# Kernel tuning notes

Measured on AMD Instinct MI355X. Metric: run time of the kernel, lower is better.

The kernel has to match this reference:

```python
"""Hybrid bidirectional encoder block (one layer) applied to two request groups with shared weights.

Inputs:
  x_prompt (BATCH, SEQ, D_MODEL), x_sample (DEC_BATCH, DEC_SEQ, D_MODEL)
  c_prompt (BATCH, D_MODEL), c_sample (DEC_BATCH, D_MODEL)  per-sequence conditioning vectors
  layer weights stacked with a leading DEPTH axis.
Outputs: (y_prompt (BATCH, SEQ, D_MODEL), y_sample (DEC_BATCH, DEC_SEQ, D_MODEL)).

Layer: adaLN(c) modulated pre-RMSNorm -> one combined input projection partitioned into
  mixer A: windowed (+-128) GQA with QK-norm, rotary, per-head sink logit (banded blocks)
  mixer B: bidirectional multi-head latent attention (low-rank q and kv, decoupled rotary key, QK-norm)
  two per-channel sigmoid branch gates
branch outputs projected to D_MODEL, gated sum, one output projection, adaLN gated residual;
then adaLN modulated pre-RMSNorm -> gated MLP with centred depthwise conv (width 3) -> gated residual.
"""
import jax, jax.numpy as jnp
from jax import lax

D_MODEL = 1024
BATCH = 8
SEQ = 4096
DEPTH = 1
DEC_BATCH = 16
DEC_SEQ = 4096

A_HEADS = 8
A_KV_HEADS = 2
A_HEAD_DIM = 64
WINDOW = 128
BLOCK = 128
B_HEADS = 8
Q_LORA = 256
KV_LORA = 128
QK_NOPE = 64
QK_ROPE = 32
V_HEAD = 64
D_FF = 2816
CONV_W = 3
ROPE_THETA = 10000.0
EPS = 1e-6
NEG_INF = -1e30

A_Q = A_HEADS * A_HEAD_DIM
A_KV = A_KV_HEADS * A_HEAD_DIM
B_QK = QK_NOPE + QK_ROPE
IN_SPLITS = (A_Q, A_Q + A_KV, A_Q + 2 * A_KV, A_Q + 2 * A_KV + Q_LORA, A_Q + 2 * A_KV + Q_LORA + KV_LORA, A_Q + 2 * A_KV + Q_LORA + KV_LORA + QK_ROPE, A_Q + 2 * A_KV + Q_LORA + KV_LORA + QK_ROPE + D_MODEL)
IN_TOTAL = A_Q + 2 * A_KV + Q_LORA + KV_LORA + QK_ROPE + 2 * D_MODEL


def _rmsnorm(x, g):
    xf = x.astype(jnp.float32)
    y = xf * lax.rsqrt(jnp.mean(xf * xf, axis=-1, keepdims=True) + EPS)
    return y.astype(x.dtype) * g


def _rope_tables(seq, dim, dtype):
    inv = 1.0 / (ROPE_THETA ** (jnp.arange(0, dim, 2, dtype=jnp.float32) / dim))
    ang = jnp.arange(seq, dtype=jnp.float32)[:, None] * inv[None, :]
    return jnp.cos(ang).astype(dtype), jnp.sin(ang).astype(dtype)


def _apply_rope(x, cos, sin):
    c = cos[:, None, :]
    s = sin[:, None, :]
    x1, x2 = jnp.split(x, 2, axis=-1)
    return jnp.concatenate([x1 * c - x2 * s, x1 * s + x2 * c], axis=-1)


def _band(t):
    b, s, hk, d = t.shape
    nb = s // BLOCK
    tp = jnp.pad(t, ((0, 0), (BLOCK, BLOCK), (0, 0), (0, 0))).reshape(b, nb + 2, BLOCK, hk, d)
    return jnp.concatenate([tp[:, :-2], tp[:, 1:-1], tp[:, 2:]], axis=2)


def _window_attention(q, k, v, sink):
    b, s, h, dh = q.shape
    hkv = k.shape[2]
    grp = h // hkv
    nb = s // BLOCK
    qb = q.reshape(b, nb, BLOCK, hkv, grp, dh)
    kb = _band(k)
    vb = _band(v)
    sc = jnp.einsum('bnqhgd,bnkhd->bnhgqk', qb, kb).astype(jnp.float32) * (dh ** -0.5)
    qpos = jnp.arange(nb)[:, None] * BLOCK + jnp.arange(BLOCK)[None, :]
    kpos = (jnp.arange(nb)[:, None] - 1) * BLOCK + jnp.arange(3 * BLOCK)[None, :]
    valid = ((jnp.abs(qpos[:, :, None] - kpos[:, None, :]) <= WINDOW)
             & (kpos[:, None, :] >= 0) & (kpos[:, None, :] < s))
    sc = jnp.where(valid[None, :, None, None], sc, NEG_INF)
    sk = sink.astype(jnp.float32).reshape(1, 1, hkv, grp, 1, 1)
    m = jnp.maximum(jnp.max(sc, axis=-1, keepdims=True), sk)
    p = jnp.exp(sc - m)
    p = p / (jnp.sum(p, axis=-1, keepdims=True) + jnp.exp(sk - m))
    o = jnp.einsum('bnhgqk,bnkhd->bnqhgd', p.astype(v.dtype), vb)
    return o.reshape(b, s, h * dh)


def _dense_attention_blocks(q, k, v):
    b, s, h, dq = q.shape
    dv = v.shape[-1]
    nb = s // BLOCK
    qb = jnp.moveaxis(q.reshape(b, nb, BLOCK, h, dq), 1, 0)
    scale = dq ** -0.5

    def one_block(qi):
        sc = jnp.einsum('bqhd,bkhd->bhqk', qi, k).astype(jnp.float32) * scale
        p = jax.nn.softmax(sc, axis=-1)
        return jnp.einsum('bhqk,bkhd->bqhd', p.astype(v.dtype), v)

    o = lax.map(one_block, qb)
    return jnp.moveaxis(o, 0, 1).reshape(b, s, h * dv)


def _dwconv(u, w, bias):
    s = u.shape[1]
    half = CONV_W // 2
    up = jnp.pad(u, ((0, 0), (half, half), (0, 0)))
    out = bias
    for j in range(CONV_W):
        out = out + up[:, j:j + s] * w[j]
    return out


def _layer(x, c, w_ada, b_ada, g_attn, w_in, gq_a, gk_a, sink_a, g_cq, w_uq, g_ckv, w_ukv,
           gq_b, gk_b, w_o_a, w_o_b, w_out, g_ffn, w_up, conv_w, conv_b, w_down):
    b, s, _ = x.shape
    mod = jax.nn.silu(c) @ w_ada + b_ada
    sh1, sc1, gt1, sh2, sc2, gt2 = [t[:, None, :] for t in jnp.split(mod, 6, axis=-1)]

    h = _rmsnorm(x, g_attn) * (1 + sc1) + sh1
    z = h @ w_in
    qa, ka, va, cq, ckv, kr, gla, glb = jnp.split(z, IN_SPLITS, axis=-1)

    cos_a, sin_a = _rope_tables(s, A_HEAD_DIM, x.dtype)
    qa = _apply_rope(_rmsnorm(qa.reshape(b, s, A_HEADS, A_HEAD_DIM), gq_a), cos_a, sin_a)
    ka = _apply_rope(_rmsnorm(ka.reshape(b, s, A_KV_HEADS, A_HEAD_DIM), gk_a), cos_a, sin_a)
    va = va.reshape(b, s, A_KV_HEADS, A_HEAD_DIM)
    oa = _window_attention(qa, ka, va, sink_a)

    qb = (_rmsnorm(cq, g_cq) @ w_uq).reshape(b, s, B_HEADS, B_QK)
    kv = (_rmsnorm(ckv, g_ckv) @ w_ukv).reshape(b, s, B_HEADS, QK_NOPE + V_HEAD)
    k_nope = kv[..., :QK_NOPE]
    vb = kv[..., QK_NOPE:]
    kb = jnp.concatenate([k_nope, jnp.broadcast_to(kr[:, :, None, :], (b, s, B_HEADS, QK_ROPE))], axis=-1)
    qb = _rmsnorm(qb, gq_b)
    kb = _rmsnorm(kb, gk_b)
    cos_b, sin_b = _rope_tables(s, QK_ROPE, x.dtype)
    qb = jnp.concatenate([qb[..., :QK_NOPE], _apply_rope(qb[..., QK_NOPE:], cos_b, sin_b)], axis=-1)
    kb = jnp.concatenate([kb[..., :QK_NOPE], _apply_rope(kb[..., QK_NOPE:], cos_b, sin_b)], axis=-1)
    ob = _dense_attention_blocks(qb, kb, vb)

    mix = jax.nn.sigmoid(gla) * (oa @ w_o_a) + jax.nn.sigmoid(glb) * (ob @ w_o_b)
    x = x + gt1 * (mix @ w_out)

    h2 = _rmsnorm(x, g_ffn) * (1 + sc2) + sh2
    u = _dwconv(h2 @ w_up, conv_w, conv_b)
    ua, ug = jnp.split(u, 2, axis=-1)
    x = x + gt2 * ((jax.nn.silu(ug) * ua) @ w_down)
    return x


def setup_inputs(seed: int = 0) -> dict:
    key = jax.random.key(seed)
    ks = jax.random.split(key, 32)
    f32 = jnp.float32

    def nrm(k, shape, fan_in):
        return jax.random.normal(k, shape, f32) * (fan_in ** -0.5)

    def gain(k, shape):
        return 1.0 + 0.1 * jax.random.normal(k, shape, f32)

    def small(k, shape, scale):
        return scale * jax.random.normal(k, shape, f32)

    L = DEPTH
    return {
        'x_prompt': jax.random.normal(ks[0], (BATCH, SEQ, D_MODEL), f32),
        'x_sample': jax.random.normal(ks[1], (DEC_BATCH, DEC_SEQ, D_MODEL), f32),
        'c_prompt': jax.random.normal(ks[2], (BATCH, D_MODEL), f32),
        'c_sample': jax.random.normal(ks[3], (DEC_BATCH, D_MODEL), f32),
        'w_ada': nrm(ks[4], (L, D_MODEL, 6 * D_MODEL), D_MODEL),
        'b_ada': small(ks[5], (L, 6 * D_MODEL), 0.02),
        'g_attn': gain(ks[6], (L, D_MODEL)),
        'w_in': nrm(ks[7], (L, D_MODEL, IN_TOTAL), D_MODEL),
        'gq_a': gain(ks[8], (L, A_HEAD_DIM)),
        'gk_a': gain(ks[9], (L, A_HEAD_DIM)),
        'sink_a': small(ks[10], (L, A_HEADS), 0.5),
        'g_cq': gain(ks[11], (L, Q_LORA)),
        'w_uq': nrm(ks[12], (L, Q_LORA, B_HEADS * B_QK), Q_LORA),
        'g_ckv': gain(ks[13], (L, KV_LORA)),
        'w_ukv': nrm(ks[14], (L, KV_LORA, B_HEADS * (QK_NOPE + V_HEAD)), KV_LORA),
        'gq_b': gain(ks[15], (L, B_QK)),
        'gk_b': gain(ks[16], (L, B_QK)),
        'w_o_a': nrm(ks[17], (L, A_Q, D_MODEL), A_Q),
        'w_o_b': nrm(ks[18], (L, B_HEADS * V_HEAD, D_MODEL), B_HEADS * V_HEAD),
        'w_out': nrm(ks[19], (L, D_MODEL, D_MODEL), D_MODEL),
        'g_ffn': gain(ks[20], (L, D_MODEL)),
        'w_up': nrm(ks[21], (L, D_MODEL, 2 * D_FF), D_MODEL),
        'conv_w': nrm(ks[22], (L, CONV_W, 2 * D_FF), CONV_W),
        'conv_b': small(ks[23], (L, 2 * D_FF), 0.02),
        'w_down': nrm(ks[24], (L, D_FF, D_MODEL), D_FF),
    }


def reference(x_prompt, x_sample, c_prompt, c_sample, w_ada, b_ada, g_attn, w_in, gq_a, gk_a,
              sink_a, g_cq, w_uq, g_ckv, w_ukv, gq_b, gk_b, w_o_a, w_o_b, w_out, g_ffn, w_up,
              conv_w, conv_b, w_down):
    y_prompt = x_prompt
    y_sample = x_sample
    for l in range(DEPTH):
        p = (w_ada[l], b_ada[l], g_attn[l], w_in[l], gq_a[l], gk_a[l], sink_a[l], g_cq[l], w_uq[l],
             g_ckv[l], w_ukv[l], gq_b[l], gk_b[l], w_o_a[l], w_o_b[l], w_out[l], g_ffn[l], w_up[l],
             conv_w[l], conv_b[l], w_down[l])
        y_prompt = _layer(y_prompt, c_prompt, *p)
        y_sample = _layer(y_sample, c_sample, *p)
    return (y_prompt, y_sample)
```

## Files before the change

kernel.hip:

```cpp
#include <hip/hip_runtime.h>
#include <hip/hip_cooperative_groups.h>
#include <cstdio>
#include <cstdint>
namespace cg = cooperative_groups;
#ifndef PM
#define PM 4095
#endif
#ifndef DUP
#define DUP 0
#define XSYNC 0
#endif

typedef unsigned short bf16_t;
typedef short bf16x8 __attribute__((ext_vector_type(8)));
typedef float f32x4 __attribute__((ext_vector_type(4)));
typedef unsigned u32x4 __attribute__((ext_vector_type(4)));
typedef unsigned u32x2 __attribute__((ext_vector_type(2)));
#define DI __device__ __forceinline__

constexpr int D = 1024, S = 4096, NBATCH = 24, T = NBATCH * S;
constexpr int T_PROMPT = 8 * S;
constexpr int IN_TOTAL = 3232, NZ = 1280  , NIN = NZ + 2048;
constexpr int DFF = 2816, NUP = 2 * DFF;
constexpr float EPS = 1e-6f;
constexpr float LOG2E = 1.4426950408889634f;
constexpr int NCHUNK = 4, TCH = T / NCHUNK;

constexpr size_t MiB = 1024ull * 1024ull;
constexpr size_t O_WIN = 0;
constexpr size_t O_WUQ = O_WIN + (size_t)NIN * 1024 * 2;
constexpr size_t O_WUKV = O_WUQ + 768ull * 256 * 2;
constexpr size_t O_WOA = O_WUKV + 1024ull * 128 * 2;
constexpr size_t O_WOB = O_WOA + 1024ull * 512 * 2;
constexpr size_t O_WOUT = O_WOB + 1024ull * 512 * 2;
constexpr size_t O_WUP = O_WOUT + 1024ull * 1024 * 2;
constexpr size_t O_WDN = O_WUP + (size_t)NUP * 1024 * 2;
constexpr size_t O_MODP = O_WDN + 1024ull * DFF * 2;
constexpr size_t O_MOD = O_MODP + 16ull * 24 * 6144 * 4;
constexpr size_t O_ROPEA = O_MOD + 24ull * 6144 * 4;
constexpr size_t O_ROPEB = O_ROPEA + 4096ull * 32 * 8;
constexpr size_t O_ZROW = O_ROPEB + 4096ull * 16 * 8;
constexpr size_t O_WB_END = O_ZROW + 4096;
static_assert(O_WB_END <= 48 * MiB, "weights region");
constexpr size_t O_ZS = 48 * MiB;
constexpr size_t O_QA = 288 * MiB;
constexpr size_t O_KA = O_QA + 96 * MiB;
constexpr size_t O_VTA = O_KA + 24 * MiB;
constexpr size_t O_QB = O_VTA + 24 * MiB;
constexpr size_t O_KB = O_QB + 144 * MiB;
constexpr size_t O_VTB = O_KB + 144 * MiB;
constexpr size_t O_H = 816 * MiB;
constexpr size_t O_UP = 288 * MiB;
constexpr size_t O_ACT = 288 * MiB;
constexpr size_t WS_NEED = 1008 * MiB;
static_assert(O_VTB + 96 * MiB <= O_H, "qkv region");
constexpr size_t OO_G = 0, O_OA = O_H, O_OB = O_H + 96 * MiB;

struct Params {
    const float* in[25];
    float* out;
    unsigned char* ws;
};

typedef __bf16 bf16x2_t __attribute__((ext_vector_type(2)));
typedef float f32x2_t __attribute__((ext_vector_type(2)));
DI unsigned pk2(float lo, float hi) { const f32x2_t v = {lo, hi}; return __builtin_bit_cast(unsigned, __builtin_convertvector(v, bf16x2_t)); }
DI float bflo(unsigned u) { return __uint_as_float(u << 16); }
DI float bfhi(unsigned u) { return __uint_as_float(u & 0xffff0000u); }
DI float bf2f(bf16_t v) { return __uint_as_float(((unsigned)v) << 16); }
DI bf16_t f2bf(float v) { return (bf16_t)(pk2(v, v) & 0xffffu); }
DI float fast_rcp(float x) { return __builtin_amdgcn_rcpf(x); }
DI float fast_exp2(float x) { return __builtin_amdgcn_exp2f(x); }
DI float sigmoidf_(float v) { return fast_rcp(1.f + fast_exp2(-v * LOG2E)); }
DI float xor_reduce_g(float v) { v += __shfl_xor(v, 16); v += __shfl_xor(v, 32); return v; }
DI float wave_sum(float v) {
#pragma unroll
    for (int o = 1; o < 64; o <<= 1) v += __shfl_xor(v, o);
    return v;
}
DI int perm32(int s) { const int lo = s & 31; return (s & ~31) | (((lo >> 2) & 3) << 3) | ((lo >> 4) << 2) | (lo & 3); }
DI const float* xrow_ptr(const Params& p, int t) { return t < T_PROMPT ? p.in[0] + (size_t)t * D : p.in[1] + (size_t)(t - T_PROMPT) * D; }

DI void tile_map(int L, int nN, int ntiles, int& pm, int& pn) {
    const int xcd = L & 7, q = L >> 3;
    const int Lp = xcd * (ntiles >> 3) + q;
    const int grp = Lp / (8 * nN), rem = Lp % (8 * nN);
    pm = grp * 8 + (rem & 7); pn = rem >> 3;
}

#define LAS __attribute__((address_space(3)))
#define GAS __attribute__((address_space(1)))
template <int BM, int BN, int NWM, int NWN>
DI void gemm_mainloop_p(f32x4 (&acc)[BM / NWM / 16][BN / NWN / 16], const bf16_t* const (&Ar)[BM / 32],
                        const bf16_t* __restrict__ B, int ldb, int K, char* lds) {
    constexpr int MT = BM / NWM / 16, NT = BN / NWN / 16, NA = BM / 32, NB = BN / 32, STAGE = (BM + BN) * 128;
    const int tid = threadIdx.x, lane = tid & 63, wave = tid >> 6;
    const int wm = wave / NWN, wn = wave % NWN;
    const int r = lane & 15, g = lane >> 4;
    const int lr = tid >> 3, lc = tid & 7;
    const int csrc = (lc ^ ((lr >> 1) & 7)) * 8;
    const bf16_t* Bp = B + (size_t)lr * ldb + csrc;
    const int nk = K >> 6;
    auto issue = [&](int kt, int st) {
        char* d = lds + st * STAGE + tid * 16;
#pragma unroll
        for (int i = 0; i < NA; ++i)
            __builtin_amdgcn_global_load_lds((const GAS unsigned*)(Ar[i] + kt * 64), (LAS unsigned*)(d + i * 4096), 16, 0, 0);
#pragma unroll
        for (int i = 0; i < NB; ++i)
            __builtin_amdgcn_global_load_lds((const GAS unsigned*)(Bp + (size_t)(32 * i) * ldb + kt * 64), (LAS unsigned*)(d + BM * 128 + i * 4096), 16, 0, 0);
    };
    issue(0, 0);
    __syncthreads();
    const int rsw = (r >> 1) & 7;
    for (int kt = 0; kt < nk; ++kt) {
        const int cur = kt & 1;
        if (kt + 1 < nk) issue(kt + 1, cur ^ 1);
        const char* sA = lds + cur * STAGE;
        const char* sB = sA + BM * 128;
#pragma unroll
        for (int ks = 0; ks < 2; ++ks) {
            bf16x8 wf[NT], xf[MT];
            const int co = ((ks * 4 + g) ^ rsw) * 16;
#pragma unroll
            for (int nt = 0; nt < NT; ++nt) wf[nt] = *(const bf16x8*)(sB + (wn * (NT * 16) + nt * 16 + r) * 128 + co);
#pragma unroll
            for (int mt = 0; mt < MT; ++mt) xf[mt] = *(const bf16x8*)(sA + (wm * (MT * 16) + mt * 16 + r) * 128 + co);
#pragma unroll
            for (int mt = 0; mt < MT; ++mt)
#pragma unroll
                for (int nt = 0; nt < NT; ++nt) acc[mt][nt] = __builtin_amdgcn_mfma_f32_16x16x32_bf16(wf[nt], xf[mt], acc[mt][nt], 0, 0, 0);
        }
        __syncthreads();
    }
}

template <int BM, int BN, int NWM, int NWN>
DI void gemm_mainloop(f32x4 (&acc)[BM / NWM / 16][BN / NWN / 16], const bf16_t* __restrict__ A, int lda,
                      const bf16_t* __restrict__ B, int ldb, int K, char* lds) {
    const int tid = threadIdx.x, lr = tid >> 3, lc = tid & 7;
    const bf16_t* Ar[BM / 32];
#pragma unroll
    for (int i = 0; i < BM / 32; ++i) Ar[i] = A + (size_t)(lr + 32 * i) * lda + (lc ^ ((lr >> 1) & 7)) * 8;
    gemm_mainloop_p<BM, BN, NWM, NWN>(acc, Ar, B, ldb, K, lds);
}

template <int MT, int NT>
DI void zero_acc(f32x4 (&acc)[MT][NT]) {
#pragma unroll
    for (int i = 0; i < MT; ++i)
#pragma unroll
        for (int j = 0; j < NT; ++j) acc[i][j] = (f32x4){0.f, 0.f, 0.f, 0.f};
}

DI void transpose_item(const float* __restrict__ W, int K, int N, bf16_t* __restrict__ WT, int mode, const float* __restrict__ scale,
                       float* scr, int item, int lane) {
    const int nblk = N >> 5, kb = item / nblk, nb = item % nblk, k0 = kb * 64, n0 = nb * 32;
#pragma unroll 8
    for (int i = 0; i < 32; ++i) {
        const int kk = 2 * i + (lane >> 5);
        float v = W[(size_t)(k0 + kk) * N + n0 + (lane & 31)];
        if (scale) v *= scale[k0 + kk];
        scr[kk * 33 + (lane & 31)] = v;
    }
    asm volatile("s_waitcnt lgkmcnt(0)" ::: "memory");
    const int c = lane & 7;
#pragma unroll
    for (int j = 0; j < 4; ++j) {
        const int nl = (lane >> 3) + 8 * j;
        const float* s = scr + (8 * c) * 33 + nl;
        u32x4 o;
        o.x = pk2(s[0 * 33], s[1 * 33]); o.y = pk2(s[2 * 33], s[3 * 33]); o.z = pk2(s[4 * 33], s[5 * 33]); o.w = pk2(s[6 * 33], s[7 * 33]);
        const int n = n0 + nl;
        int row;
        if (mode == 1) row = n < 1184 ? n : n + 96;
        else if (mode == 2) { const int h = n >> 7, jj = n & 127; row = jj < 64 ? h * 64 + jj : 512 + h * 64 + (jj - 64); }
        else if (mode == 3) { const int hf = n >= DFF ? 1 : 0, m2 = n - hf * DFF; row = (m2 >> 6) * 128 + hf * 64 + (m2 & 63); }
        else row = n;
        *(u32x4*)(WT + (size_t)row * K + k0 + 8 * c) = o;
    }
    asm volatile("s_waitcnt lgkmcnt(0)" ::: "memory");
}

DI void phase0(const Params& p, char* lds) {
    const int tid = threadIdx.x, bid = blockIdx.x, G = gridDim.x, lane = tid & 63, wave = tid >> 6;
    unsigned char* ws = p.ws;
    float* sc = (float*)lds;
    for (int it = bid; it < 384; it += G) {
        const int cb = it % 24, ks = it / 24;
        __syncthreads();
        for (int i = tid; i < 24 * 64; i += 256) {
            const int b = i >> 6, k = i & 63;
            const float* c = b < 8 ? p.in[2] + b * 1024 : p.in[3] + (b - 8) * 1024;
            const float v = c[ks * 64 + k];
            sc[i] = v * sigmoidf_(v);
        }
        __syncthreads();
        float a[24];
#pragma unroll
        for (int b = 0; b < 24; ++b) a[b] = 0.f;
        const int n = cb * 256 + tid;
        const float* w = p.in[4] + (size_t)(ks * 64) * 6144 + n;
        for (int k = 0; k < 64; ++k) {
            const float wv = w[(size_t)k * 6144];
#pragma unroll
            for (int b = 0; b < 24; ++b) a[b] += sc[b * 64 + k] * wv;
        }
        float* mp = (float*)(ws + O_MODP) + (size_t)(ks * 24) * 6144 + n;
#pragma unroll
        for (int b = 0; b < 24; ++b) mp[(size_t)b * 6144] = a[b];
    }
    __syncthreads();
    {
        float* scr = (float*)(lds + wave * 8448);
        const int gw = bid * 4 + wave, NGW = G * 4;
        constexpr int I0 = 16 * 101, I1 = 4 * 24, I2 = 2 * 32, I3 = 8 * 32, I4 = 8 * 32, I5 = 16 * 32, I6 = 16 * 176, I7 = 44 * 32;
        constexpr int NI = I0 + I1 + I2 + I3 + I4 + I5 + I6 + I7;
        for (int it = gw; it < NI; it += NGW) {
            int q = it;
            if (q < I0) { transpose_item(p.in[7], 1024, IN_TOTAL, (bf16_t*)(ws + O_WIN), 1, nullptr, scr, q, lane); continue; } q -= I0;
            if (q < I1) { transpose_item(p.in[12], 256, 768, (bf16_t*)(ws + O_WUQ), 0, p.in[11], scr, q, lane); continue; } q -= I1;
            if (q < I2) { transpose_item(p.in[14], 128, 1024, (bf16_t*)(ws + O_WUKV), 2, p.in[13], scr, q, lane); continue; } q -= I2;
            if (q < I3) { transpose_item(p.in[17], 512, 1024, (bf16_t*)(ws + O_WOA), 0, nullptr, scr, q, lane); continue; } q -= I3;
            if (q < I4) { transpose_item(p.in[18], 512, 1024, (bf16_t*)(ws + O_WOB), 0, nullptr, scr, q, lane); continue; } q -= I4;
            if (q < I5) { transpose_item(p.in[19], 1024, 1024, (bf16_t*)(ws + O_WOUT), 0, nullptr, scr, q, lane); continue; } q -= I5;
            if (q < I6) { transpose_item(p.in[21], 1024, NUP, (bf16_t*)(ws + O_WUP), 3, nullptr, scr, q, lane); continue; } q -= I6;
            transpose_item(p.in[24], DFF, 1024, (bf16_t*)(ws + O_WDN), 0, nullptr, scr, q, lane);
        }
    }
    const int gt = bid * 256 + tid, NGT = G * 256;
    for (int i = gt; i < 4096 * 48; i += NGT) {
        const int pos = i / 48, j = i % 48;
        float inv;
        if (j < 32) inv = exp2f(-(float)(2 * j) * (1.f / 64.f) * 13.287712379549449f);
        else inv = exp2f(-(float)(2 * (j - 32)) * (1.f / 32.f) * 13.287712379549449f);
        const float ang = (float)pos * inv;
        float rev = ang * 0.15915494309189535f;
        rev -= floorf(rev);
        const float sn = __builtin_amdgcn_sinf(rev), cs = __builtin_amdgcn_cosf(rev);
        float2* dst = j < 32 ? (float2*)(ws + O_ROPEA) + pos * 32 + j : (float2*)(ws + O_ROPEB) + pos * 16 + (j - 32);
        *dst = make_float2(cs, sn);
    }
    for (int i = gt; i < 96 * 1024 / 8; i += NGT) *(u32x4*)((bf16_t*)(ws + O_WIN) + 1184 * 1024 + (size_t)i * 8) = (u32x4){0u, 0u, 0u, 0u};
    if (gt < 256) *(u32x4*)(ws + O_ZROW + gt * 16) = (u32x4){0u, 0u, 0u, 0u};
}

DI void phase0m(const Params& p) {
    const int gt = blockIdx.x * 256 + threadIdx.x, NGT = gridDim.x * 256;
    const float* mp = (const float*)(p.ws + O_MODP);
    float* mod = (float*)(p.ws + O_MOD);
    for (int i = gt; i < 24 * 6144; i += NGT) {
        float s = p.in[5][i % 6144];
#pragma unroll
        for (int ks = 0; ks < 16; ++ks) s += mp[(size_t)ks * 24 * 6144 + i];
        mod[i] = s;
    }
}

DI void norm_pass(const Params& p, bool second, bf16_t* dst) {
    const int lane = threadIdx.x & 63, gw = blockIdx.x * 4 + (threadIdx.x >> 6), NGW = gridDim.x * 4;
    const float* gwt = second ? p.in[20] : p.in[6];
    const float* mod = (const float*)(p.ws + O_MOD);
    f32x4 gv[4];
#pragma unroll
    for (int j = 0; j < 4; ++j) gv[j] = *((const f32x4*)gwt + 64 * j + lane);
    for (int t = gw; t < T; t += NGW) {
        const float* xr = second ? p.out + (size_t)t * D : xrow_ptr(p, t);
        const int b = t >> 12;
        const float* sh = mod + (size_t)b * 6144 + (second ? 3072 : 0);
        const float* sc = sh + 1024;
        f32x4 v[4]; float s = 0.f;
#pragma unroll
        for (int j = 0; j < 4; ++j) { v[j] = *((const f32x4*)xr + 64 * j + lane); s += (v[j].x * v[j].x + v[j].y * v[j].y) + (v[j].z * v[j].z + v[j].w * v[j].w); }
        const float rstd = rsqrtf(wave_sum(s) * (1.f / D) + EPS);
        u32x2* o = (u32x2*)(dst + (size_t)t * D) + lane;
#pragma unroll
        for (int j = 0; j < 4; ++j) {
            const f32x4 scv = *((const f32x4*)sc + 64 * j + lane), shv = *((const f32x4*)sh + 64 * j + lane);
            f32x4 y;
            y.x = v[j].x * rstd * gv[j].x * (1.f + scv.x) + shv.x; y.y = v[j].y * rstd * gv[j].y * (1.f + scv.y) + shv.y;
            y.z = v[j].z * rstd * gv[j].z * (1.f + scv.z) + shv.z; y.w = v[j].w * rstd * gv[j].w * (1.f + scv.w) + shv.w;
            o[64 * j] = (u32x2){pk2(y.x, y.y), pk2(y.z, y.w)};
        }
    }
}

DI void phase1(const Params& p, char* lds) {
    const bf16_t* H = (const bf16_t*)(p.ws + O_H);
    const bf16_t* W = (const bf16_t*)(p.ws + O_WIN);
    bf16_t* ZS = (bf16_t*)(p.ws + O_ZS);
    bf16_t* Gt = (bf16_t*)((unsigned char*)p.out + OO_G);
    constexpr int nM = T / 128, nN = NIN / 128, NTILES = nM * nN;
    const int lane = threadIdx.x & 63, wave = threadIdx.x >> 6, wm = wave >> 1, wn = wave & 1, r = lane & 15, g = lane >> 4;
    for (int L = blockIdx.x; L < NTILES; L += gridDim.x) {
        int pm, pn; tile_map(L, nN, NTILES, pm, pn);
        f32x4 acc[4][4]; zero_acc(acc);
        gemm_mainloop<128, 128, 2, 2>(acc, H + (size_t)pm * 128 * 1024, 1024, W + (size_t)pn * 128 * 1024, 1024, 1024, lds);
        const int col0 = pn * 128 + wn * 64 + g * 4;
#pragma unroll
        for (int mt = 0; mt < 4; ++mt) {
            const int m = pm * 128 + wm * 64 + mt * 16 + r;
#pragma unroll
            for (int nt = 0; nt < 4; ++nt) {
                const int n = col0 + nt * 16;
                const f32x4 a = acc[mt][nt];
                if (pn < NZ / 128) *(u32x2*)(ZS + (size_t)m * NZ + n) = (u32x2){pk2(a.x, a.y), pk2(a.z, a.w)};
                else *(u32x2*)(Gt + (size_t)m * 2048 + (n - NZ)) = (u32x2){pk2(sigmoidf_(a.x), sigmoidf_(a.y)), pk2(sigmoidf_(a.z), sigmoidf_(a.w))};
            }
        }
    }
}

template <int NCH>
DI float row_sumsq(const bf16_t* rowp, int g) {
    float s = 0.f;
#pragma unroll
    for (int c = 0; c < NCH; ++c) {
        const u32x4 v = *(const u32x4*)(rowp + (g * NCH + c) * 8);
#pragma unroll
        for (int e = 0; e < 4; ++e) { const float a = bflo(v[e]), b = bfhi(v[e]); s += a * a + b * b; }
    }
    return xor_reduce_g(s);
}

DI void phase2(const Params& p, char* lds) {
    unsigned char* ws = p.ws;
    const bf16_t* ZS = (const bf16_t*)(ws + O_ZS);
    const int tid = threadIdx.x, lane = tid & 63, wave = tid >> 6, r = lane & 15, g = lane >> 4;
    const float2* ropeA = (const float2*)(ws + O_ROPEA);
    const float2* ropeB = (const float2*)(ws + O_ROPEB);
    constexpr int NTL = T / 128;
    for (int it = blockIdx.x; it < NTL * 8; it += gridDim.x) {
        const int tile = it >> 3, sub = it & 7, t0 = tile * 128, b = t0 >> 12, s0 = t0 & (S - 1);
        {
            const int h = sub;
            f32x4 acc[2][6]; zero_acc(acc);
            gemm_mainloop<128, 96, 4, 1>(acc, ZS + (size_t)t0 * NZ + 768, NZ, (const bf16_t*)(ws + O_WUQ) + (size_t)h * 96 * 256, 256, 256, lds);
            const float* gq = p.in[15];
            const float qs = 0.10206207261596577f * LOG2E;
            bf16_t* QB = (bf16_t*)(ws + O_QB) + ((size_t)(b * 8 + h) * S) * 96;
#pragma unroll
            for (int mt = 0; mt < 2; ++mt) {
                const int ml = wave * 32 + mt * 16 + r, sp = s0 + ml;
                const float rstd = rsqrtf(row_sumsq<8>(ZS + (size_t)(t0 + ml) * NZ + 768, g) * (1.f / 256.f) + EPS);
                float ss = 0.f;
#pragma unroll
                for (int nt = 0; nt < 6; ++nt) { acc[mt][nt] = acc[mt][nt] * rstd; const f32x4 a = acc[mt][nt]; ss += (a.x * a.x + a.y * a.y) + (a.z * a.z + a.w * a.w); }
                const float r2 = rsqrtf(xor_reduce_g(ss) * (1.f / 96.f) + EPS);
#pragma unroll
                for (int nt = 0; nt < 6; ++nt) {
                    const f32x4 gg = *(const f32x4*)(gq + nt * 16 + g * 4);
                    acc[mt][nt] = acc[mt][nt] * r2 * gg;
                }
#pragma unroll
                for (int j = 0; j < 4; ++j) {
                    const float2 cs = ropeB[sp * 16 + g * 4 + j];
                    const float x1 = acc[mt][4][j], x2 = acc[mt][5][j];
                    acc[mt][4][j] = x1 * cs.x - x2 * cs.y;
                    acc[mt][5][j] = x1 * cs.y + x2 * cs.x;
                }
                bf16_t* qrow = QB + (size_t)sp * 96 + g * 4;
#pragma unroll
                for (int nt = 0; nt < 6; ++nt) { const f32x4 a = acc[mt][nt] * qs; *(u32x2*)(qrow + nt * 16) = (u32x2){pk2(a.x, a.y), pk2(a.z, a.w)}; }
                __builtin_amdgcn_sched_barrier(0);
            }
        }
    }
    for (int it = blockIdx.x; it < NTL * 4; it += gridDim.x) {
        const int tile = it >> 2, hp = it & 3, t0 = tile * 128, b = t0 >> 12, s0 = t0 & (S - 1);
        {
            f32x4 acc[4][4]; zero_acc(acc);
            gemm_mainloop<128, 128, 2, 2>(acc, ZS + (size_t)t0 * NZ + 1024, NZ,
                                          (const bf16_t*)(ws + O_WUKV) + (size_t)(hp * 128) * 128, 128, 128, lds);
            const int wm = wave >> 1, wn = wave & 1, h = hp * 2 + wn;
            {
                const float* gk = p.in[16];
                bf16_t* KB = (bf16_t*)(ws + O_KB) + ((size_t)(b * 8 + h) * S) * 96;
#pragma unroll
                for (int mt = 0; mt < 4; ++mt) {
                    const int ml = wm * 64 + mt * 16 + r, sp = s0 + ml;
                    const bf16_t* zrow = ZS + (size_t)(t0 + ml) * NZ;
                    const float rstd = rsqrtf(row_sumsq<4>(zrow + 1024, g) * (1.f / 128.f) + EPS);
                    const u32x2 k1 = *(const u32x2*)(zrow + 1152 + g * 4), k2 = *(const u32x2*)(zrow + 1168 + g * 4);
                    float x1[4] = {bflo(k1.x), bfhi(k1.x), bflo(k1.y), bfhi(k1.y)};
                    float x2[4] = {bflo(k2.x), bfhi(k2.x), bflo(k2.y), bfhi(k2.y)};
                    float ss = 0.f;
#pragma unroll
                    for (int j = 0; j < 4; ++j) ss += x1[j] * x1[j] + x2[j] * x2[j];
#pragma unroll
                    for (int nt = 0; nt < 4; ++nt) { acc[mt][nt] = acc[mt][nt] * rstd; const f32x4 a = acc[mt][nt]; ss += (a.x * a.x + a.y * a.y) + (a.z * a.z + a.w * a.w); }
                    const float r2 = rsqrtf(xor_reduce_g(ss) * (1.f / 96.f) + EPS);
                    bf16_t* krow = KB + (size_t)sp * 96 + g * 4;
#pragma unroll
                    for (int nt = 0; nt < 4; ++nt) {
                        const f32x4 gg = *(const f32x4*)(gk + nt * 16 + g * 4);
                        const f32x4 a = acc[mt][nt] * r2 * gg;
                        *(u32x2*)(krow + nt * 16) = (u32x2){pk2(a.x, a.y), pk2(a.z, a.w)};
                    }
                    const f32x4 g1 = *(const f32x4*)(gk + 64 + g * 4), g2 = *(const f32x4*)(gk + 80 + g * 4);
                    float o1[4], o2[4];
#pragma unroll
                    for (int j = 0; j < 4; ++j) {
                        const float2 cs = ropeB[sp * 16 + g * 4 + j];
                        const float y1 = x1[j] * r2 * g1[j], y2 = x2[j] * r2 * g2[j];
                        o1[j] = y1 * cs.x - y2 * cs.y; o2[j] = y1 * cs.y + y2 * cs.x;
                    }
                    *(u32x2*)(krow + 64) = (u32x2){pk2(o1[0], o1[1]), pk2(o1[2], o1[3])};
                    *(u32x2*)(krow + 80) = (u32x2){pk2(o2[0], o2[1]), pk2(o2[2], o2[3])};
                    __builtin_amdgcn_sched_barrier(0);
                }
            }
        }
    }
    for (int it = blockIdx.x; it < NTL * 4; it += gridDim.x) {
        const int tile = it >> 2, hp = it & 3, t0 = tile * 128, b = t0 >> 12, s0 = t0 & (S - 1);
        {
            f32x4 acc[4][4]; zero_acc(acc);
            gemm_mainloop<128, 128, 2, 2>(acc, ZS + (size_t)t0 * NZ + 1024, NZ,
                                          (const bf16_t*)(ws + O_WUKV) + (size_t)(512 + hp * 128) * 128, 128, 128, lds);
            const int wm = wave >> 1, wn = wave & 1, h = hp * 2 + wn;
            {
                bf16_t* VT = (bf16_t*)(ws + O_VTB) + ((size_t)(b * 8 + h) * 64) * S;
#pragma unroll
                for (int mt = 0; mt < 4; ++mt) {
                    const int ml = wm * 64 + mt * 16 + r, sp = s0 + ml;
                    const float rstd = rsqrtf(row_sumsq<4>(ZS + (size_t)(t0 + ml) * NZ + 1024, g) * (1.f / 128.f) + EPS);
                    const int ps = perm32(sp);
#pragma unroll
                    for (int nt = 0; nt < 4; ++nt)
#pragma unroll
                        for (int j = 0; j < 4; ++j) VT[(size_t)(nt * 16 + g * 4 + j) * S + ps] = f2bf(acc[mt][nt][j] * rstd);
                    __builtin_amdgcn_sched_barrier(0);
                }
            }
        }
    }
    __syncthreads();
    for (int tile = blockIdx.x; tile < NTL; tile += gridDim.x) {
        const int t0 = tile * 128, b = t0 >> 12, s0 = t0 & (S - 1);
        {
            const float* gqa = p.in[8];
            const float* gka = p.in[9];
            const int half = lane >> 5, i = lane & 31;
            const float qs = 0.125f * LOG2E;
            const float gq1 = gqa[i], gq2 = gqa[32 + i], gk1 = gka[i], gk2 = gka[32 + i];
            for (int tt0 = wave * 4; tt0 < 128; tt0 += 16) {
                float x1[4][5], x2[4][5]; float2 cs[4];
#pragma unroll
                for (int u = 0; u < 4; ++u) {
                    const bf16_t* zrow = ZS + (size_t)(t0 + tt0 + u) * NZ;
                    cs[u] = ropeA[(s0 + tt0 + u) * 32 + i];
#pragma unroll
                    for (int q = 0; q < 5; ++q) { const int hd = 2 * q + half; x1[u][q] = bf2f(zrow[hd * 64 + i]); x2[u][q] = bf2f(zrow[hd * 64 + 32 + i]); }
                }
#pragma unroll
                for (int u = 0; u < 4; ++u) {
                    const int sp = s0 + tt0 + u;
#pragma unroll
                    for (int q = 0; q < 5; ++q) {
                        const int hd = 2 * q + half;
                        float ss = x1[u][q] * x1[u][q] + x2[u][q] * x2[u][q];
#pragma unroll
                        for (int o = 1; o < 32; o <<= 1) ss += __shfl_xor(ss, o);
                        const float rr = rsqrtf(ss * (1.f / 64.f) + EPS);
                        const bool isq = q < 4;
                        const float y1 = x1[u][q] * rr * (isq ? gq1 : gk1), y2 = x2[u][q] * rr * (isq ? gq2 : gk2);
                        float o1 = y1 * cs[u].x - y2 * cs[u].y, o2 = y1 * cs[u].y + y2 * cs[u].x;
                        bf16_t* dst;
                        if (isq) { o1 *= qs; o2 *= qs; dst = (bf16_t*)(ws + O_QA) + ((size_t)(b * 8 + hd) * S + sp) * 64; }
                        else dst = (bf16_t*)(ws + O_KA) + ((size_t)(b * 2 + (hd - 8)) * S + sp) * 64;
                        dst[i] = f2bf(o1); dst[32 + i] = f2bf(o2);
                    }
                }
            }
            __syncthreads();
            bf16_t* tl = (bf16_t*)lds;
            for (int idx = tid; idx < 128 * 16; idx += 256) {
                const int tt = idx >> 4, c = idx & 15;
                const u32x4 v = *(const u32x4*)(ZS + (size_t)(t0 + tt) * NZ + 640 + c * 8);
                u32x2* d2 = (u32x2*)(tl + tt * 132 + c * 8);
                d2[0] = (u32x2){v.x, v.y}; d2[1] = (u32x2){v.z, v.w};
            }
            __syncthreads();
            bf16_t* VT = (bf16_t*)(ws + O_VTA) + ((size_t)(b * 2) * 64) * S;
            for (int idx = tid; idx < 128 * 128; idx += 256) {
                const int pp = idx & 127, dd = idx >> 7;
                const int lo = pp & 31;
                const int tt = (pp & ~31) | (((lo >> 2) & 1) << 4) | ((lo >> 3) << 2) | (lo & 3);
                VT[(size_t)dd * S + s0 + pp] = tl[tt * 132 + dd];
            }
            __syncthreads();
        }
    }
}

template <int DQK, bool WIN>
DI void attn_item(const bf16_t* __restrict__ Qw, const bf16_t* __restrict__ Kb, const bf16_t* __restrict__ Vt, int key0, int ntiles, int q0,
                  float shift2, float sink_term, bf16_t* __restrict__ Ow, int ldo, char* lds) {
    constexpr int KS = DQK / 32, CH = DQK / 8, KSTR = DQK * 2 + 32, NKL = CH * 64 / 256, VSTR = 160, STAGE = 64 * 224 + 64 * VSTR;
    const int tid = threadIdx.x, lane = tid & 63, r = lane & 15, g = lane >> 4;
    bf16x8 qf[2][KS];
#pragma unroll
    for (int qt = 0; qt < 2; ++qt)
#pragma unroll
        for (int ks = 0; ks < KS; ++ks) qf[qt][ks] = *(const bf16x8*)(Qw + (size_t)(qt * 16 + r) * DQK + ks * 32 + g * 8);
    f32x4 oacc[4][2];
#pragma unroll
    for (int i = 0; i < 4; ++i) { oacc[i][0] = (f32x4){0.f, 0.f, 0.f, 0.f}; oacc[i][1] = (f32x4){0.f, 0.f, 0.f, 0.f}; }
    float lsum[2] = {0.f, 0.f};
    u32x4 rk[NKL], rv[2];
    int krow[NKL], kc[NKL];
#pragma unroll
    for (int i = 0; i < NKL; ++i) { const int idx = tid + 256 * i; krow[i] = idx / CH; kc[i] = idx % CH; }
    const int vrow = tid >> 3, vc = tid & 7;
    auto gload = [&](int tile) {
        const int kb = key0 + tile * 64;
#pragma unroll
        for (int i = 0; i < NKL; ++i) rk[i] = *(const u32x4*)(Kb + (size_t)(kb + krow[i]) * DQK + kc[i] * 8);
#pragma unroll
        for (int i = 0; i < 2; ++i) rv[i] = *(const u32x4*)(Vt + (size_t)(vrow + 32 * i) * S + kb + vc * 8);
    };
    auto lstore = [&](int st) {
        char* sK = lds + st * STAGE; char* sV = sK + 64 * 224;
#pragma unroll
        for (int i = 0; i < NKL; ++i) *(u32x4*)(sK + krow[i] * KSTR + kc[i] * 16) = rk[i];
#pragma unroll
        for (int i = 0; i < 2; ++i) *(u32x4*)(sV + (vrow + 32 * i) * VSTR + vc * 16) = rv[i];
    };
    __syncthreads();
    gload(0); lstore(0);
    __syncthreads();
    for (int tile = 0; tile < ntiles; ++tile) {
        const int cur = tile & 1;
        const bool more = tile + 1 < ntiles;
        if (more) gload(tile + 1);
        const char* sK = lds + cur * STAGE; const char* sV = sK + 64 * 224;
        f32x4 sacc[4][2];
#pragma unroll
        for (int kt = 0; kt < 4; ++kt) {
            sacc[kt][0] = (f32x4){0.f, 0.f, 0.f, 0.f}; sacc[kt][1] = (f32x4){0.f, 0.f, 0.f, 0.f};
#pragma unroll
            for (int ks = 0; ks < KS; ++ks) {
                const bf16x8 kf = *(const bf16x8*)(sK + (kt * 16 + r) * KSTR + (ks * 4 + g) * 16);
                sacc[kt][0] = __builtin_amdgcn_mfma_f32_16x16x32_bf16(kf, qf[0][ks], sacc[kt][0], 0, 0, 0);
                sacc[kt][1] = __builtin_amdgcn_mfma_f32_16x16x32_bf16(kf, qf[1][ks], sacc[kt][1], 0, 0, 0);
            }
        }
        const int kbase = key0 + tile * 64 + g * 4;
#pragma unroll
        for (int kt = 0; kt < 4; ++kt)
#pragma unroll
            for (int qt = 0; qt < 2; ++qt)
#pragma unroll
                for (int j = 0; j < 4; ++j) {
                    float pv = fast_exp2(sacc[kt][qt][j] - shift2);
                    if (WIN) { const int dlt = (kbase + kt * 16 + j) - (q0 + qt * 16 + r); if (dlt > 128 || dlt < -128) pv = 0.f; }
                    sacc[kt][qt][j] = pv; lsum[qt] += pv;
                }
#pragma unroll
        for (int kk = 0; kk < 2; ++kk) {
            bf16x8 pb[2];
#pragma unroll
            for (int qt = 0; qt < 2; ++qt) {
                u32x4 u;
                u.x = pk2(sacc[2 * kk][qt][0], sacc[2 * kk][qt][1]); u.y = pk2(sacc[2 * kk][qt][2], sacc[2 * kk][qt][3]);
                u.z = pk2(sacc[2 * kk + 1][qt][0], sacc[2 * kk + 1][qt][1]); u.w = pk2(sacc[2 * kk + 1][qt][2], sacc[2 * kk + 1][qt][3]);
                pb[qt] = __builtin_bit_cast(bf16x8, u);
            }
#pragma unroll
            for (int dt = 0; dt < 4; ++dt) {
                const bf16x8 vf = *(const bf16x8*)(sV + (dt * 16 + r) * VSTR + (kk * 4 + g) * 16);
                oacc[dt][0] = __builtin_amdgcn_mfma_f32_16x16x32_bf16(vf, pb[0], oacc[dt][0], 0, 0, 0);
                oacc[dt][1] = __builtin_amdgcn_mfma_f32_16x16x32_bf16(vf, pb[1], oacc[dt][1], 0, 0, 0);
            }
        }
        if (more) lstore(cur ^ 1);
        __syncthreads();
    }
#pragma unroll
    for (int qt = 0; qt < 2; ++qt) {
        const float inv = fast_rcp(xor_reduce_g(lsum[qt]) + sink_term);
        bf16_t* orow = Ow + (size_t)(qt * 16 + r) * ldo + g * 4;
#pragma unroll
        for (int dt = 0; dt < 4; ++dt) { const f32x4 a = oacc[dt][qt] * inv; *(u32x2*)(orow + dt * 16) = (u32x2){pk2(a.x, a.y), pk2(a.z, a.w)}; }
    }
}

DI float max_abs(const float* v, int n) { float m = 0.f; for (int i = 0; i < n; ++i) m = fmaxf(m, fabsf(v[i])); return m; }

DI void phase3(const Params& p, char* lds) {
    unsigned char* ws = p.ws;
    const int wave = threadIdx.x >> 6;
    const float shiftB = 9.797958971132712f * max_abs(p.in[15], 96) * max_abs(p.in[16], 96) * LOG2E;
    const float shiftA = 8.f * max_abs(p.in[8], 64) * max_abs(p.in[9], 64) * LOG2E;
    bf16_t* OA = (bf16_t*)(p.ws + O_OA);
    bf16_t* OB = (bf16_t*)(p.ws + O_OB);
    constexpr int NB_ITEMS = 24 * 8 * 32, NA_ITEMS = 24 * 2 * 128;
    for (int L = blockIdx.x; L < NB_ITEMS; L += gridDim.x) {
        const int idx = (L & 7) * (NB_ITEMS / 8) + (L >> 3);
        const int bh = idx >> 5, qb = idx & 31, b = bh >> 3, h = bh & 7;
        const int q0 = qb * 128 + wave * 32;
        attn_item<96, false>((const bf16_t*)(ws + O_QB) + ((size_t)bh * S + q0) * 96, (const bf16_t*)(ws + O_KB) + (size_t)bh * S * 96,
                             (const bf16_t*)(ws + O_VTB) + (size_t)bh * 64 * S, 0, S / 64, q0, shiftB, 0.f,
                             OB + ((size_t)b * S + q0) * 512 + h * 64, 512, lds);
    }
    for (int L = blockIdx.x; L < NA_ITEMS; L += gridDim.x) {
        const int idx = (L & 7) * (NA_ITEMS / 8) + (L >> 3);
        const int bk = idx >> 7, qb = idx & 127, b = bk >> 1, kvh = bk & 1;
        const int q0 = qb * 32, hd = kvh * 4 + wave;
        int ks = (q0 - 128) & ~63; if (ks < 0) ks = 0;
        int ke = (q0 + 32 + 128 + 63) & ~63; if (ke > S) ke = S;
        const float sink_term = fast_exp2(p.in[10][hd] * LOG2E - shiftA);
        attn_item<64, true>((const bf16_t*)(ws + O_QA) + ((size_t)(b * 8 + hd) * S + q0) * 64, (const bf16_t*)(ws + O_KA) + (size_t)bk * S * 64,
                            (const bf16_t*)(ws + O_VTA) + (size_t)bk * 64 * S, ks, (ke - ks) >> 6, q0, shiftA, sink_term,
                            OA + ((size_t)b * S + q0) * 512 + hd * 64, 512, lds);
    }
}

DI void phase4(const Params& p, char* lds) {
    const bf16_t* OA = (const bf16_t*)(p.ws + O_OA);
    const bf16_t* OB = (const bf16_t*)(p.ws + O_OB);
    const bf16_t* Gt = (const bf16_t*)((unsigned char*)p.out + OO_G);
    bf16_t* MIX = (bf16_t*)(p.ws + O_ZS);
    constexpr int nM = T / 128, nN = 8, NTILES = nM * nN;
    const int lane = threadIdx.x & 63, wave = threadIdx.x >> 6, wm = wave >> 1, wn = wave & 1, r = lane & 15, g = lane >> 4;
    for (int L = blockIdx.x; L < NTILES; L += gridDim.x) {
        int pm, pn; tile_map(L, nN, NTILES, pm, pn);
        f32x4 acc[4][4]; u32x2 mixp[4][4]; zero_acc(acc);
        gemm_mainloop<128, 128, 2, 2>(acc, OA + (size_t)pm * 128 * 512, 512, (const bf16_t*)(p.ws + O_WOA) + (size_t)pn * 128 * 512, 512, 512, lds);
        const int col0 = pn * 128 + wn * 64 + g * 4;
#pragma unroll
        for (int mt = 0; mt < 4; ++mt) {
            const int m = pm * 128 + wm * 64 + mt * 16 + r;
#pragma unroll
            for (int nt = 0; nt < 4; ++nt) {
                const u32x2 gv = *(const u32x2*)(Gt + (size_t)m * 2048 + col0 + nt * 16);
                const f32x4 a = acc[mt][nt];
                mixp[mt][nt] = (u32x2){pk2(a.x * bflo(gv.x), a.y * bfhi(gv.x)), pk2(a.z * bflo(gv.y), a.w * bfhi(gv.y))};
            }
        }
        zero_acc(acc);
        gemm_mainloop<128, 128, 2, 2>(acc, OB + (size_t)pm * 128 * 512, 512, (const bf16_t*)(p.ws + O_WOB) + (size_t)pn * 128 * 512, 512, 512, lds);
#pragma unroll
        for (int mt = 0; mt < 4; ++mt) {
            const int m = pm * 128 + wm * 64 + mt * 16 + r;
#pragma unroll
            for (int nt = 0; nt < 4; ++nt) {
                const u32x2 gv = *(const u32x2*)(Gt + (size_t)m * 2048 + 1024 + col0 + nt * 16);
                const f32x4 a = acc[mt][nt]; const u32x2 mx = mixp[mt][nt];
                const float o0 = bflo(mx.x) + a.x * bflo(gv.x), o1 = bfhi(mx.x) + a.y * bfhi(gv.x), o2 = bflo(mx.y) + a.z * bflo(gv.y), o3 = bfhi(mx.y) + a.w * bfhi(gv.y);
                *(u32x2*)(MIX + (size_t)m * 1024 + col0 + nt * 16) = (u32x2){pk2(o0, o1), pk2(o2, o3)};
            }
        }
    }
}

DI void phase5(const Params& p, char* lds) {
    const bf16_t* MIX = (const bf16_t*)(p.ws + O_ZS);
    const float* mod = (const float*)(p.ws + O_MOD);
    constexpr int nM = T / 128, nN = 8, NTILES = nM * nN;
    const int lane = threadIdx.x & 63, wave = threadIdx.x >> 6, wm = wave >> 1, wn = wave & 1, r = lane & 15, g = lane >> 4;
    for (int L = blockIdx.x; L < NTILES; L += gridDim.x) {
        int pm, pn; tile_map(L, nN, NTILES, pm, pn);
        f32x4 acc[4][4]; zero_acc(acc);
        gemm_mainloop<128, 128, 2, 2>(acc, MIX + (size_t)pm * 128 * 1024, 1024, (const bf16_t*)(p.ws + O_WOUT) + (size_t)pn * 128 * 1024, 1024, 1024, lds);
        const int col0 = pn * 128 + wn * 64 + g * 4;
        const int b = (pm * 128) >> 12;
        const float* gt1 = mod + (size_t)b * 6144 + 2048;
#pragma unroll
        for (int mt = 0; mt < 4; ++mt) {
            const int m = pm * 128 + wm * 64 + mt * 16 + r;
            const float* xr = xrow_ptr(p, m);
#pragma unroll
            for (int nt = 0; nt < 4; ++nt) {
                const int n = col0 + nt * 16;
                const f32x4 xv = *(const f32x4*)(xr + n), gv = *(const f32x4*)(gt1 + n);
                *(f32x4*)(p.out + (size_t)m * D + n) = xv + gv * acc[mt][nt];
            }
        }
    }
}

DI void unpack8(const u32x4 v, float (&f)[8]) {
    f[0] = bflo(v.x); f[1] = bfhi(v.x); f[2] = bflo(v.y); f[3] = bfhi(v.y); f[4] = bflo(v.z); f[5] = bfhi(v.z); f[6] = bflo(v.w); f[7] = bfhi(v.w);
}

DI void phase7(const Params& p, char* lds) {
    const bf16_t* H2 = (const bf16_t*)(p.ws + O_H);
    const bf16_t* ZR = (const bf16_t*)(p.ws + O_ZROW);
    bf16_t* ACT = (bf16_t*)(p.ws + O_ACT);
    const float* cw = p.in[22];
    const float* cb = p.in[23];
    constexpr int TPS = 33, nM = NBATCH * TPS, nN = DFF / 64, NTILES = nM * nN, ROWB = 272;
    const int tid = threadIdx.x, lane = tid & 63, wave = tid >> 6, wm = wave >> 1, wn = wave & 1, r = lane & 15, g = lane >> 4;
    const int lr = tid >> 3, lc = tid & 7, csrc = (lc ^ ((lr >> 1) & 7)) * 8;
    for (int L = blockIdx.x; L < NTILES; L += gridDim.x) {
        int pm, pn; tile_map(L, nN, NTILES, pm, pn);
        const int b = pm / TPS, j = pm % TPS, u0 = 126 * j - 1;
        const bf16_t* Ar[4];
#pragma unroll
        for (int i = 0; i < 4; ++i) {
            const int sr = u0 + lr + 32 * i;
            Ar[i] = ((unsigned)sr < (unsigned)S ? H2 + ((size_t)b * S + sr) * 1024 : ZR) + csrc;
        }
        f32x4 acc[4][4]; zero_acc(acc);
        gemm_mainloop_p<128, 128, 2, 2>(acc, Ar, (const bf16_t*)(p.ws + O_WUP) + (size_t)pn * 128 * 1024, 1024, 1024, lds);
#pragma unroll
        for (int mt = 0; mt < 4; ++mt)
#pragma unroll
            for (int nt = 0; nt < 4; ++nt) {
                const f32x4 a = acc[mt][nt];
                *(u32x2*)(lds + (wm * 64 + mt * 16 + r) * ROWB + (wn * 64 + nt * 16 + g * 4) * 2) = (u32x2){pk2(a.x, a.y), pk2(a.z, a.w)};
            }
        __syncthreads();
        {
            const int cc = tid & 7, rr = tid >> 3;
            const int ca = pn * 64 + cc * 8, cg = DFF + ca;
            float wa[3][8], wg[3][8], ba[8], bg[8];
#pragma unroll
            for (int q = 0; q < 2; ++q) {
#pragma unroll
                for (int t = 0; t < 3; ++t) {
                    const f32x4 x = *(const f32x4*)(cw + t * NUP + ca + 4 * q), y = *(const f32x4*)(cw + t * NUP + cg + 4 * q);
#pragma unroll
                    for (int e = 0; e < 4; ++e) { wa[t][4 * q + e] = x[e]; wg[t][4 * q + e] = y[e]; }
                }
                const f32x4 x = *(const f32x4*)(cb + ca + 4 * q), y = *(const f32x4*)(cb + cg + 4 * q);
#pragma unroll
                for (int e = 0; e < 4; ++e) { ba[4 * q + e] = x[e]; bg[4 * q + e] = y[e]; }
            }
#pragma unroll
            for (int q = 0; q < 4; ++q) {
                const int o = rr + 32 * q, so = 126 * j + o;
                if (o < 126 && so < S) {
                    float a0[8], a1[8], a2[8], g0[8], g1[8], g2[8];
                    const char* e0 = lds + o * ROWB + cc * 16;
                    unpack8(*(const u32x4*)(e0), a0); unpack8(*(const u32x4*)(e0 + ROWB), a1); unpack8(*(const u32x4*)(e0 + 2 * ROWB), a2);
                    unpack8(*(const u32x4*)(e0 + 128), g0); unpack8(*(const u32x4*)(e0 + ROWB + 128), g1); unpack8(*(const u32x4*)(e0 + 2 * ROWB + 128), g2);
                    float av[8];
#pragma unroll
                    for (int e = 0; e < 8; ++e) {
                        const float ua = ba[e] + wa[0][e] * a0[e] + wa[1][e] * a1[e] + wa[2][e] * a2[e];
                        const float ug = bg[e] + wg[0][e] * g0[e] + wg[1][e] * g1[e] + wg[2][e] * g2[e];
                        av[e] = ug * sigmoidf_(ug) * ua;
                    }
                    u32x4 ov; ov.x = pk2(av[0], av[1]); ov.y = pk2(av[2], av[3]); ov.z = pk2(av[4], av[5]); ov.w = pk2(av[6], av[7]);
                    *(u32x4*)(ACT + ((size_t)b * S + so) * DFF + ca) = ov;
                }
            }
        }
        __syncthreads();
    }
}

DI void phase8(const Params& p, char* lds) {
    constexpr int chunk = 0;
    const bf16_t* ACT = (const bf16_t*)(p.ws + O_ACT);
    const float* mod = (const float*)(p.ws + O_MOD);
    constexpr int nM = T / 128, nN = 8, NTILES = nM * nN;
    const int lane = threadIdx.x & 63, wave = threadIdx.x >> 6, wm = wave >> 1, wn = wave & 1, r = lane & 15, g = lane >> 4;
    for (int L = blockIdx.x; L < NTILES; L += gridDim.x) {
        int pm, pn; tile_map(L, nN, NTILES, pm, pn);
        f32x4 acc[4][4]; zero_acc(acc);
        gemm_mainloop<128, 128, 2, 2>(acc, ACT + (size_t)pm * 128 * DFF, DFF, (const bf16_t*)(p.ws + O_WDN) + (size_t)pn * 128 * DFF, DFF, DFF, lds);
        const int col0 = pn * 128 + wn * 64 + g * 4;
        const int mg0 = chunk * TCH + pm * 128;
        const int b = mg0 >> 12;
        const float* gt2 = mod + (size_t)b * 6144 + 5120;
#pragma unroll
        for (int mt = 0; mt < 4; ++mt) {
            const int m = mg0 + wm * 64 + mt * 16 + r;
#pragma unroll
            for (int nt = 0; nt < 4; ++nt) {
                const int n = col0 + nt * 16;
                float* op = p.out + (size_t)m * D + n;
                const f32x4 xv = *(const f32x4*)op, gv = *(const f32x4*)(gt2 + n);
                *(f32x4*)op = xv + gv * acc[mt][nt];
            }
        }
    }
}

__global__ void __launch_bounds__(256, 2) fwd_megakernel(Params p) {
    __shared__ __attribute__((aligned(16))) char lds[65536];
    cg::grid_group grid = cg::this_grid();
#if PM & 1
    phase0(p, lds);
#endif
    grid.sync();
    for (int xs = 0; xs < XSYNC; ++xs) grid.sync();
#if PM & 2
    phase0m(p);
#endif
    grid.sync();
#if PM & 4
    norm_pass(p, false, (bf16_t*)(p.ws + O_H));
#endif
    grid.sync();
#if PM & 8
    phase1(p, lds);
#if DUP & 8
    grid.sync();
    phase1(p, lds);
#endif
#endif
    grid.sync();
#if PM & 16
    phase2(p, lds);
#if DUP & 16
    grid.sync();
    phase2(p, lds);
#endif
#endif
    grid.sync();
#if PM & 32
    phase3(p, lds);
#if DUP & 32
    grid.sync();
    phase3(p, lds);
#endif
#endif
    grid.sync();
#if PM & 64
    phase4(p, lds);
#endif
    grid.sync();
#if PM & 128
    phase5(p, lds);
#endif
    grid.sync();
#if PM & 256
    norm_pass(p, true, (bf16_t*)(p.ws + O_H));
#endif
    grid.sync();
#if PM & 512
    phase7(p, lds);
#endif
    grid.sync();
#if PM & 2048
    phase8(p, lds);
#endif
}

extern "C" void kernel_launch(void* const* d_in, const int* in_sizes, int n_in, void* d_out, int out_size, void* d_ws, size_t ws_size,
                              hipStream_t stream) {
    static int grid_blocks = 0;
    if (!grid_blocks) {
        int dev = 0, cus = 0, per_cu = 0;
        hipGetDevice(&dev);
        hipDeviceGetAttribute(&cus, hipDeviceAttributeMultiprocessorCount, dev);
        hipOccupancyMaxActiveBlocksPerMultiprocessor(&per_cu, fwd_megakernel, 256, 0);
        if (per_cu < 1) per_cu = 1;
        if (per_cu > 2) per_cu = 2;
        grid_blocks = cus * per_cu;
        if (n_in != 25 || ws_size < WS_NEED || out_size != T * D)
            fprintf(stderr, "kernel_launch: unexpected sizes n_in=%d ws=%zu out=%d\n", n_in, ws_size, out_size);
    }
    Params p{};
    for (int i = 0; i < 25; ++i) p.in[i] = (const float*)d_in[i];
    p.out = (float*)d_out;
    p.ws = (unsigned char*)d_ws;
    void* args[] = {&p};
    hipError_t e = hipLaunchCooperativeKernel((void*)fwd_megakernel, dim3(grid_blocks), dim3(256), args, 0, stream);
    if (e != hipSuccess) fprintf(stderr, "cooperative launch failed: %s (grid %d)\n", hipGetErrorString(e), grid_blocks);
}
```

Measured before the change: 6.587 ms.

## Switch megakernel to 512-thread blocks with 256x256 GEMM tiles

Relaunches the cooperative megakernel with 512-thread blocks, one per CU, and 128 KiB of LDS. The large GEMM phases (input projection, output projection, down projection) move to 256x256 tiles and the others to 128x256 tiles, with the up-projection weight interleave changed to match. The non-GEMM phases run each 256-thread half as a virtual block with its own LDS slice. It also fixes the windowed-attention key range at 5 tiles. The aim is more operand reuse per tile and fewer global loads, at the cost of higher register pressure, larger LDS stages and coarser load balance.

```diff
diff --git a/kernel.hip b/kernel.hip
--- a/kernel.hip
+++ b/kernel.hip
@@ -17,6 +17,9 @@
 typedef unsigned u32x4 __attribute__((ext_vector_type(4)));
 typedef unsigned u32x2 __attribute__((ext_vector_type(2)));
 #define DI __device__ __forceinline__
+#define TID4 ((int)(threadIdx.x & 255))
+#define VBID ((int)(blockIdx.x * 2 + (threadIdx.x >> 8)))
+#define VGRID ((int)(gridDim.x * 2))
 
 constexpr int D = 1024, S = 4096, NBATCH = 24, T = NBATCH * S;
 constexpr int T_PROMPT = 8 * S;
@@ -91,10 +94,11 @@
 #define LAS __attribute__((address_space(3)))
 #define GAS __attribute__((address_space(1)))
 template <int BM, int BN, int NWM, int NWN>
-DI void gemm_mainloop_p(f32x4 (&acc)[BM / NWM / 16][BN / NWN / 16], const bf16_t* const (&Ar)[BM / 32],
-                        const bf16_t* __restrict__ B, int ldb, int K, char* lds) {
-    constexpr int MT = BM / NWM / 16, NT = BN / NWN / 16, NA = BM / 32, NB = BN / 32, STAGE = (BM + BN) * 128;
-    const int tid = threadIdx.x, lane = tid & 63, wave = tid >> 6;
+DI void gemm_mainloop_p(f32x4 (&acc)[BM / NWM / 16][BN / NWN / 16], const bf16_t* const (&Ar)[BM / (NWM * NWN * 8)],
+                        const bf16_t* __restrict__ B, int ldb, int K, char* lds, const int tid) {
+    constexpr int RPR = NWM * NWN * 8;
+    constexpr int MT = BM / NWM / 16, NT = BN / NWN / 16, NA = BM / RPR, NB = BN / RPR, STAGE = (BM + BN) * 128, RB = RPR * 128;
+    const int lane = tid & 63, wave = tid >> 6;
     const int wm = wave / NWN, wn = wave % NWN;
     const int r = lane & 15, g = lane >> 4;
     const int lr = tid >> 3, lc = tid & 7;
@@ -105,10 +109,10 @@
         char* d = lds + st * STAGE + tid * 16;
 #pragma unroll
         for (int i = 0; i < NA; ++i)
-            __builtin_amdgcn_global_load_lds((const GAS unsigned*)(Ar[i] + kt * 64), (LAS unsigned*)(d + i * 4096), 16, 0, 0);
+            __builtin_amdgcn_global_load_lds((const GAS unsigned*)(Ar[i] + kt * 64), (LAS unsigned*)(d + i * RB), 16, 0, 0);
 #pragma unroll
         for (int i = 0; i < NB; ++i)
-            __builtin_amdgcn_global_load_lds((const GAS unsigned*)(Bp + (size_t)(32 * i) * ldb + kt * 64), (LAS unsigned*)(d + BM * 128 + i * 4096), 16, 0, 0);
+            __builtin_amdgcn_global_load_lds((const GAS unsigned*)(Bp + (size_t)(RPR * i) * ldb + kt * 64), (LAS unsigned*)(d + BM * 128 + i * RB), 16, 0, 0);
     };
     issue(0, 0);
     __syncthreads();
@@ -137,12 +141,13 @@
 
 template <int BM, int BN, int NWM, int NWN>
 DI void gemm_mainloop(f32x4 (&acc)[BM / NWM / 16][BN / NWN / 16], const bf16_t* __restrict__ A, int lda,
-                      const bf16_t* __restrict__ B, int ldb, int K, char* lds) {
-    const int tid = threadIdx.x, lr = tid >> 3, lc = tid & 7;
-    const bf16_t* Ar[BM / 32];
-#pragma unroll
-    for (int i = 0; i < BM / 32; ++i) Ar[i] = A + (size_t)(lr + 32 * i) * lda + (lc ^ ((lr >> 1) & 7)) * 8;
-    gemm_mainloop_p<BM, BN, NWM, NWN>(acc, Ar, B, ldb, K, lds);
+                      const bf16_t* __restrict__ B, int ldb, int K, char* lds, const int tid) {
+    constexpr int RPR = NWM * NWN * 8;
+    const int lr = tid >> 3, lc = tid & 7;
+    const bf16_t* Ar[BM / RPR];
+#pragma unroll
+    for (int i = 0; i < BM / RPR; ++i) Ar[i] = A + (size_t)(lr + RPR * i) * lda + (lc ^ ((lr >> 1) & 7)) * 8;
+    gemm_mainloop_p<BM, BN, NWM, NWN>(acc, Ar, B, ldb, K, lds, tid);
 }
 
 template <int MT, int NT>
@@ -175,7 +180,7 @@
         int row;
         if (mode == 1) row = n < 1184 ? n : n + 96;
         else if (mode == 2) { const int h = n >> 7, jj = n & 127; row = jj < 64 ? h * 64 + jj : 512 + h * 64 + (jj - 64); }
-        else if (mode == 3) { const int hf = n >= DFF ? 1 : 0, m2 = n - hf * DFF; row = (m2 >> 6) * 128 + hf * 64 + (m2 & 63); }
+        else if (mode == 3) { const int hf = n >= DFF ? 1 : 0, m2 = n - hf * DFF; row = (m2 >> 7) * 256 + hf * 128 + (m2 & 127); }
         else row = n;
         *(u32x4*)(WT + (size_t)row * K + k0 + 8 * c) = o;
     }
@@ -183,7 +188,7 @@
 }
 
 DI void phase0(const Params& p, char* lds) {
-    const int tid = threadIdx.x, bid = blockIdx.x, G = gridDim.x, lane = tid & 63, wave = tid >> 6;
+    const int tid = TID4, bid = VBID, G = VGRID, lane = tid & 63, wave = tid >> 6;
     unsigned char* ws = p.ws;
     float* sc = (float*)lds;
     for (int it = bid; it < 384; it += G) {
@@ -246,7 +251,7 @@
 }
 
 DI void phase0m(const Params& p) {
-    const int gt = blockIdx.x * 256 + threadIdx.x, NGT = gridDim.x * 256;
+    const int gt = VBID * 256 + TID4, NGT = VGRID * 256;
     const float* mp = (const float*)(p.ws + O_MODP);
     float* mod = (float*)(p.ws + O_MOD);
     for (int i = gt; i < 24 * 6144; i += NGT) {
@@ -258,7 +263,7 @@
 }
 
 DI void norm_pass(const Params& p, bool second, bf16_t* dst) {
-    const int lane = threadIdx.x & 63, gw = blockIdx.x * 4 + (threadIdx.x >> 6), NGW = gridDim.x * 4;
+    const int lane = TID4 & 63, gw = VBID * 4 + (TID4 >> 6), NGW = VGRID * 4;
     const float* gwt = second ? p.in[20] : p.in[6];
     const float* mod = (const float*)(p.ws + O_MOD);
     f32x4 gv[4];
@@ -290,21 +295,21 @@
     const bf16_t* W = (const bf16_t*)(p.ws + O_WIN);
     bf16_t* ZS = (bf16_t*)(p.ws + O_ZS);
     bf16_t* Gt = (bf16_t*)((unsigned char*)p.out + OO_G);
-    constexpr int nM = T / 128, nN = NIN / 128, NTILES = nM * nN;
-    const int lane = threadIdx.x & 63, wave = threadIdx.x >> 6, wm = wave >> 1, wn = wave & 1, r = lane & 15, g = lane >> 4;
+    constexpr int nM = T / 256, nN = NIN / 256, NTILES = nM * nN;
+    const int tid = threadIdx.x, lane = tid & 63, wave = tid >> 6, wm = wave >> 2, wn = wave & 3, r = lane & 15, g = lane >> 4;
     for (int L = blockIdx.x; L < NTILES; L += gridDim.x) {
         int pm, pn; tile_map(L, nN, NTILES, pm, pn);
-        f32x4 acc[4][4]; zero_acc(acc);
-        gemm_mainloop<128, 128, 2, 2>(acc, H + (size_t)pm * 128 * 1024, 1024, W + (size_t)pn * 128 * 1024, 1024, 1024, lds);
-        const int col0 = pn * 128 + wn * 64 + g * 4;
-#pragma unroll
-        for (int mt = 0; mt < 4; ++mt) {
-            const int m = pm * 128 + wm * 64 + mt * 16 + r;
+        f32x4 acc[8][4]; zero_acc(acc);
+        gemm_mainloop<256, 256, 2, 4>(acc, H + (size_t)pm * 256 * 1024, 1024, W + (size_t)pn * 256 * 1024, 1024, 1024, lds, tid);
+        const int col0 = pn * 256 + wn * 64 + g * 4;
+#pragma unroll
+        for (int mt = 0; mt < 8; ++mt) {
+            const int m = pm * 256 + wm * 128 + mt * 16 + r;
 #pragma unroll
             for (int nt = 0; nt < 4; ++nt) {
                 const int n = col0 + nt * 16;
                 const f32x4 a = acc[mt][nt];
-                if (pn < NZ / 128) *(u32x2*)(ZS + (size_t)m * NZ + n) = (u32x2){pk2(a.x, a.y), pk2(a.z, a.w)};
+                if (pn < NZ / 256) *(u32x2*)(ZS + (size_t)m * NZ + n) = (u32x2){pk2(a.x, a.y), pk2(a.z, a.w)};
                 else *(u32x2*)(Gt + (size_t)m * 2048 + (n - NZ)) = (u32x2){pk2(sigmoidf_(a.x), sigmoidf_(a.y)), pk2(sigmoidf_(a.z), sigmoidf_(a.w))};
             }
         }
@@ -326,16 +331,16 @@
 DI void phase2(const Params& p, char* lds) {
     unsigned char* ws = p.ws;
     const bf16_t* ZS = (const bf16_t*)(ws + O_ZS);
-    const int tid = threadIdx.x, lane = tid & 63, wave = tid >> 6, r = lane & 15, g = lane >> 4;
+    const int tid = TID4, lane = tid & 63, wave = tid >> 6, r = lane & 15, g = lane >> 4;
     const float2* ropeA = (const float2*)(ws + O_ROPEA);
     const float2* ropeB = (const float2*)(ws + O_ROPEB);
     constexpr int NTL = T / 128;
-    for (int it = blockIdx.x; it < NTL * 8; it += gridDim.x) {
+    for (int it = VBID; it < NTL * 8; it += VGRID) {
         const int tile = it >> 3, sub = it & 7, t0 = tile * 128, b = t0 >> 12, s0 = t0 & (S - 1);
         {
             const int h = sub;
             f32x4 acc[2][6]; zero_acc(acc);
-            gemm_mainloop<128, 96, 4, 1>(acc, ZS + (size_t)t0 * NZ + 768, NZ, (const bf16_t*)(ws + O_WUQ) + (size_t)h * 96 * 256, 256, 256, lds);
+            gemm_mainloop<128, 96, 4, 1>(acc, ZS + (size_t)t0 * NZ + 768, NZ, (const bf16_t*)(ws + O_WUQ) + (size_t)h * 96 * 256, 256, 256, lds, tid);
             const float* gq = p.in[15];
             const float qs = 0.10206207261596577f * LOG2E;
             bf16_t* QB = (bf16_t*)(ws + O_QB) + ((size_t)(b * 8 + h) * S) * 96;
@@ -366,12 +371,12 @@
             }
         }
     }
-    for (int it = blockIdx.x; it < NTL * 4; it += gridDim.x) {
+    for (int it = VBID; it < NTL * 4; it += VGRID) {
         const int tile = it >> 2, hp = it & 3, t0 = tile * 128, b = t0 >> 12, s0 = t0 & (S - 1);
         {
             f32x4 acc[4][4]; zero_acc(acc);
             gemm_mainloop<128, 128, 2, 2>(acc, ZS + (size_t)t0 * NZ + 1024, NZ,
-                                          (const bf16_t*)(ws + O_WUKV) + (size_t)(hp * 128) * 128, 128, 128, lds);
+                                          (const bf16_t*)(ws + O_WUKV) + (size_t)(hp * 128) * 128, 128, 128, lds, tid);
             const int wm = wave >> 1, wn = wave & 1, h = hp * 2 + wn;
             {
                 const float* gk = p.in[16];
@@ -412,12 +417,12 @@
             }
         }
     }
-    for (int it = blockIdx.x; it < NTL * 4; it += gridDim.x) {
+    for (int it = VBID; it < NTL * 4; it += VGRID) {
         const int tile = it >> 2, hp = it & 3, t0 = tile * 128, b = t0 >> 12, s0 = t0 & (S - 1);
         {
             f32x4 acc[4][4]; zero_acc(acc);
             gemm_mainloop<128, 128, 2, 2>(acc, ZS + (size_t)t0 * NZ + 1024, NZ,
-                                          (const bf16_t*)(ws + O_WUKV) + (size_t)(512 + hp * 128) * 128, 128, 128, lds);
+                                          (const bf16_t*)(ws + O_WUKV) + (size_t)(512 + hp * 128) * 128, 128, 128, lds, tid);
             const int wm = wave >> 1, wn = wave & 1, h = hp * 2 + wn;
             {
                 bf16_t* VT = (bf16_t*)(ws + O_VTB) + ((size_t)(b * 8 + h) * 64) * S;
@@ -436,7 +441,7 @@
         }
     }
     __syncthreads();
-    for (int tile = blockIdx.x; tile < NTL; tile += gridDim.x) {
+    for (int tile = VBID; tile < NTL; tile += VGRID) {
         const int t0 = tile * 128, b = t0 >> 12, s0 = t0 & (S - 1);
         {
             const float* gqa = p.in[8];
@@ -498,7 +503,7 @@
 DI void attn_item(const bf16_t* __restrict__ Qw, const bf16_t* __restrict__ Kb, const bf16_t* __restrict__ Vt, int key0, int ntiles, int q0,
                   float shift2, float sink_term, bf16_t* __restrict__ Ow, int ldo, char* lds) {
     constexpr int KS = DQK / 32, CH = DQK / 8, KSTR = DQK * 2 + 32, NKL = CH * 64 / 256, VSTR = 160, STAGE = 64 * 224 + 64 * VSTR;
-    const int tid = threadIdx.x, lane = tid & 63, r = lane & 15, g = lane >> 4;
+    const int tid = TID4, lane = tid & 63, r = lane & 15, g = lane >> 4;
     bf16x8 qf[2][KS];
 #pragma unroll
     for (int qt = 0; qt < 2; ++qt)
@@ -590,13 +595,13 @@
 
 DI void phase3(const Params& p, char* lds) {
     unsigned char* ws = p.ws;
-    const int wave = threadIdx.x >> 6;
+    const int wave = TID4 >> 6;
     const float shiftB = 9.797958971132712f * max_abs(p.in[15], 96) * max_abs(p.in[16], 96) * LOG2E;
     const float shiftA = 8.f * max_abs(p.in[8], 64) * max_abs(p.in[9], 64) * LOG2E;
     bf16_t* OA = (bf16_t*)(p.ws + O_OA);
     bf16_t* OB = (bf16_t*)(p.ws + O_OB);
     constexpr int NB_ITEMS = 24 * 8 * 32, NA_ITEMS = 24 * 2 * 128;
-    for (int L = blockIdx.x; L < NB_ITEMS; L += gridDim.x) {
+    for (int L = VBID; L < NB_ITEMS; L += VGRID) {
         const int idx = (L & 7) * (NB_ITEMS / 8) + (L >> 3);
         const int bh = idx >> 5, qb = idx & 31, b = bh >> 3, h = bh & 7;
         const int q0 = qb * 128 + wave * 32;
@@ -604,15 +609,14 @@
                              (const bf16_t*)(ws + O_VTB) + (size_t)bh * 64 * S, 0, S / 64, q0, shiftB, 0.f,
                              OB + ((size_t)b * S + q0) * 512 + h * 64, 512, lds);
     }
-    for (int L = blockIdx.x; L < NA_ITEMS; L += gridDim.x) {
+    for (int L = VBID; L < NA_ITEMS; L += VGRID) {
         const int idx = (L & 7) * (NA_ITEMS / 8) + (L >> 3);
         const int bk = idx >> 7, qb = idx & 127, b = bk >> 1, kvh = bk & 1;
         const int q0 = qb * 32, hd = kvh * 4 + wave;
-        int ks = (q0 - 128) & ~63; if (ks < 0) ks = 0;
-        int ke = (q0 + 32 + 128 + 63) & ~63; if (ke > S) ke = S;
+        int ks = (q0 - 128) & ~63; if (ks < 0) ks = 0; if (ks > S - 320) ks = S - 320;
         const float sink_term = fast_exp2(p.in[10][hd] * LOG2E - shiftA);
         attn_item<64, true>((const bf16_t*)(ws + O_QA) + ((size_t)(b * 8 + hd) * S + q0) * 64, (const bf16_t*)(ws + O_KA) + (size_t)bk * S * 64,
-                            (const bf16_t*)(ws + O_VTA) + (size_t)bk * 64 * S, ks, (ke - ks) >> 6, q0, shiftA, sink_term,
+                            (const bf16_t*)(ws + O_VTA) + (size_t)bk * 64 * S, ks, 5, q0, shiftA, sink_term,
                             OA + ((size_t)b * S + q0) * 512 + hd * 64, 512, lds);
     }
 }
@@ -622,13 +626,13 @@
     const bf16_t* OB = (const bf16_t*)(p.ws + O_OB);
     const bf16_t* Gt = (const bf16_t*)((unsigned char*)p.out + OO_G);
     bf16_t* MIX = (bf16_t*)(p.ws + O_ZS);
-    constexpr int nM = T / 128, nN = 8, NTILES = nM * nN;
-    const int lane = threadIdx.x & 63, wave = threadIdx.x >> 6, wm = wave >> 1, wn = wave & 1, r = lane & 15, g = lane >> 4;
+    constexpr int nM = T / 128, nN = 4, NTILES = nM * nN;
+    const int tid = threadIdx.x, lane = tid & 63, wave = tid >> 6, wm = wave >> 2, wn = wave & 3, r = lane & 15, g = lane >> 4;
     for (int L = blockIdx.x; L < NTILES; L += gridDim.x) {
         int pm, pn; tile_map(L, nN, NTILES, pm, pn);
         f32x4 acc[4][4]; u32x2 mixp[4][4]; zero_acc(acc);
-        gemm_mainloop<128, 128, 2, 2>(acc, OA + (size_t)pm * 128 * 512, 512, (const bf16_t*)(p.ws + O_WOA) + (size_t)pn * 128 * 512, 512, 512, lds);
-        const int col0 = pn * 128 + wn * 64 + g * 4;
+        gemm_mainloop<128, 256, 2, 4>(acc, OA + (size_t)pm * 128 * 512, 512, (const bf16_t*)(p.ws + O_WOA) + (size_t)pn * 256 * 512, 512, 512, lds, tid);
+        const int col0 = pn * 256 + wn * 64 + g * 4;
 #pragma unroll
         for (int mt = 0; mt < 4; ++mt) {
             const int m = pm * 128 + wm * 64 + mt * 16 + r;
@@ -640,7 +644,7 @@
             }
         }
         zero_acc(acc);
-        gemm_mainloop<128, 128, 2, 2>(acc, OB + (size_t)pm * 128 * 512, 512, (const bf16_t*)(p.ws + O_WOB) + (size_t)pn * 128 * 512, 512, 512, lds);
+        gemm_mainloop<128, 256, 2, 4>(acc, OB + (size_t)pm * 128 * 512, 512, (const bf16_t*)(p.ws + O_WOB) + (size_t)pn * 256 * 512, 512, 512, lds, tid);
 #pragma unroll
         for (int mt = 0; mt < 4; ++mt) {
             const int m = pm * 128 + wm * 64 + mt * 16 + r;
@@ -658,18 +662,18 @@
 DI void phase5(const Params& p, char* lds) {
     const bf16_t* MIX = (const bf16_t*)(p.ws + O_ZS);
     const float* mod = (const float*)(p.ws + O_MOD);
-    constexpr int nM = T / 128, nN = 8, NTILES = nM * nN;
-    const int lane = threadIdx.x & 63, wave = threadIdx.x >> 6, wm = wave >> 1, wn = wave & 1, r = lane & 15, g = lane >> 4;
+    constexpr int nM = T / 256, nN = 4, NTILES = nM * nN;
+    const int tid = threadIdx.x, lane = tid & 63, wave = tid >> 6, wm = wave >> 2, wn = wave & 3, r = lane & 15, g = lane >> 4;
     for (int L = blockIdx.x; L < NTILES; L += gridDim.x) {
         int pm, pn; tile_map(L, nN, NTILES, pm, pn);
-        f32x4 acc[4][4]; zero_acc(acc);
-        gemm_mainloop<128, 128, 2, 2>(acc, MIX + (size_t)pm * 128 * 1024, 1024, (const bf16_t*)(p.ws + O_WOUT) + (size_t)pn * 128 * 1024, 1024, 1024, lds);
-        const int col0 = pn * 128 + wn * 64 + g * 4;
-        const int b = (pm * 128) >> 12;
+        f32x4 acc[8][4]; zero_acc(acc);
+        gemm_mainloop<256, 256, 2, 4>(acc, MIX + (size_t)pm * 256 * 1024, 1024, (const bf16_t*)(p.ws + O_WOUT) + (size_t)pn * 256 * 1024, 1024, 1024, lds, tid);
+        const int col0 = pn * 256 + wn * 64 + g * 4;
+        const int b = (pm * 256) >> 12;
         const float* gt1 = mod + (size_t)b * 6144 + 2048;
 #pragma unroll
-        for (int mt = 0; mt < 4; ++mt) {
-            const int m = pm * 128 + wm * 64 + mt * 16 + r;
+        for (int mt = 0; mt < 8; ++mt) {
+            const int m = pm * 256 + wm * 128 + mt * 16 + r;
             const float* xr = xrow_ptr(p, m);
 #pragma unroll
             for (int nt = 0; nt < 4; ++nt) {
@@ -691,20 +695,20 @@
     bf16_t* ACT = (bf16_t*)(p.ws + O_ACT);
     const float* cw = p.in[22];
     const float* cb = p.in[23];
-    constexpr int TPS = 33, nM = NBATCH * TPS, nN = DFF / 64, NTILES = nM * nN, ROWB = 272;
-    const int tid = threadIdx.x, lane = tid & 63, wave = tid >> 6, wm = wave >> 1, wn = wave & 1, r = lane & 15, g = lane >> 4;
+    constexpr int TPS = 33, nM = NBATCH * TPS, nN = DFF / 128, NTILES = nM * nN, ROWB = 528;
+    const int tid = threadIdx.x, lane = tid & 63, wave = tid >> 6, wm = wave >> 2, wn = wave & 3, r = lane & 15, g = lane >> 4;
     const int lr = tid >> 3, lc = tid & 7, csrc = (lc ^ ((lr >> 1) & 7)) * 8;
     for (int L = blockIdx.x; L < NTILES; L += gridDim.x) {
         int pm, pn; tile_map(L, nN, NTILES, pm, pn);
         const int b = pm / TPS, j = pm % TPS, u0 = 126 * j - 1;
-        const bf16_t* Ar[4];
-#pragma unroll
-        for (int i = 0; i < 4; ++i) {
-            const int sr = u0 + lr + 32 * i;
+        const bf16_t* Ar[2];
+#pragma unroll
+        for (int i = 0; i < 2; ++i) {
+            const int sr = u0 + lr + 64 * i;
             Ar[i] = ((unsigned)sr < (unsigned)S ? H2 + ((size_t)b * S + sr) * 1024 : ZR) + csrc;
         }
         f32x4 acc[4][4]; zero_acc(acc);
-        gemm_mainloop_p<128, 128, 2, 2>(acc, Ar, (const bf16_t*)(p.ws + O_WUP) + (size_t)pn * 128 * 1024, 1024, 1024, lds);
+        gemm_mainloop_p<128, 256, 2, 4>(acc, Ar, (const bf16_t*)(p.ws + O_WUP) + (size_t)pn * 256 * 1024, 1024, 1024, lds, tid);
 #pragma unroll
         for (int mt = 0; mt < 4; ++mt)
 #pragma unroll
@@ -714,8 +718,8 @@
             }
         __syncthreads();
         {
-            const int cc = tid & 7, rr = tid >> 3;
-            const int ca = pn * 64 + cc * 8, cg = DFF + ca;
+            const int cc = tid & 15, rr = tid >> 4;
+            const int ca = pn * 128 + cc * 8, cg = DFF + ca;
             float wa[3][8], wg[3][8], ba[8], bg[8];
 #pragma unroll
             for (int q = 0; q < 2; ++q) {
@@ -736,7 +740,7 @@
                     float a0[8], a1[8], a2[8], g0[8], g1[8], g2[8];
                     const char* e0 = lds + o * ROWB + cc * 16;
                     unpack8(*(const u32x4*)(e0), a0); unpack8(*(const u32x4*)(e0 + ROWB), a1); unpack8(*(const u32x4*)(e0 + 2 * ROWB), a2);
-                    unpack8(*(const u32x4*)(e0 + 128), g0); unpack8(*(const u32x4*)(e0 + ROWB + 128), g1); unpack8(*(const u32x4*)(e0 + 2 * ROWB + 128), g2);
+                    unpack8(*(const u32x4*)(e0 + 256), g0); unpack8(*(const u32x4*)(e0 + ROWB + 256), g1); unpack8(*(const u32x4*)(e0 + 2 * ROWB + 256), g2);
                     float av[8];
 #pragma unroll
                     for (int e = 0; e < 8; ++e) {
@@ -754,22 +758,20 @@
 }
 
 DI void phase8(const Params& p, char* lds) {
-    constexpr int chunk = 0;
     const bf16_t* ACT = (const bf16_t*)(p.ws + O_ACT);
     const float* mod = (const float*)(p.ws + O_MOD);
-    constexpr int nM = T / 128, nN = 8, NTILES = nM * nN;
-    const int lane = threadIdx.x & 63, wave = threadIdx.x >> 6, wm = wave >> 1, wn = wave & 1, r = lane & 15, g = lane >> 4;
+    constexpr int nM = T / 256, nN = 4, NTILES = nM * nN;
+    const int tid = threadIdx.x, lane = tid & 63, wave = tid >> 6, wm = wave >> 2, wn = wave & 3, r = lane & 15, g = lane >> 4;
     for (int L = blockIdx.x; L < NTILES; L += gridDim.x) {
         int pm, pn; tile_map(L, nN, NTILES, pm, pn);
-        f32x4 acc[4][4]; zero_acc(acc);
-        gemm_mainloop<128, 128, 2, 2>(acc, ACT + (size_t)pm * 128 * DFF, DFF, (const bf16_t*)(p.ws + O_WDN) + (size_t)pn * 128 * DFF, DFF, DFF, lds);
-        const int col0 = pn * 128 + wn * 64 + g * 4;
-        const int mg0 = chunk * TCH + pm * 128;
-        const int b = mg0 >> 12;
+        f32x4 acc[8][4]; zero_acc(acc);
+        gemm_mainloop<256, 256, 2, 4>(acc, ACT + (size_t)pm * 256 * DFF, DFF, (const bf16_t*)(p.ws + O_WDN) + (size_t)pn * 256 * DFF, DFF, DFF, lds, tid);
+        const int col0 = pn * 256 + wn * 64 + g * 4;
+        const int b = (pm * 256) >> 12;
         const float* gt2 = mod + (size_t)b * 6144 + 5120;
 #pragma unroll
-        for (int mt = 0; mt < 4; ++mt) {
-            const int m = mg0 + wm * 64 + mt * 16 + r;
+        for (int mt = 0; mt < 8; ++mt) {
+            const int m = pm * 256 + wm * 128 + mt * 16 + r;
 #pragma unroll
             for (int nt = 0; nt < 4; ++nt) {
                 const int n = col0 + nt * 16;
@@ -781,65 +783,31 @@
     }
 }
 
-__global__ void __launch_bounds__(256, 2) fwd_megakernel(Params p) {
-    __shared__ __attribute__((aligned(16))) char lds[65536];
+__global__ void __launch_bounds__(512) fwd_megakernel(Params p) {
+    __shared__ __attribute__((aligned(16))) char lds[131072];
     cg::grid_group grid = cg::this_grid();
-#if PM & 1
-    phase0(p, lds);
-#endif
-    grid.sync();
-    for (int xs = 0; xs < XSYNC; ++xs) grid.sync();
-#if PM & 2
+    char* lds4 = lds + (threadIdx.x >> 8) * 65536;
+    phase0(p, lds4);
+    grid.sync();
     phase0m(p);
-#endif
-    grid.sync();
-#if PM & 4
+    grid.sync();
     norm_pass(p, false, (bf16_t*)(p.ws + O_H));
-#endif
-    grid.sync();
-#if PM & 8
+    grid.sync();
     phase1(p, lds);
-#if DUP & 8
-    grid.sync();
-    phase1(p, lds);
-#endif
-#endif
-    grid.sync();
-#if PM & 16
-    phase2(p, lds);
-#if DUP & 16
-    grid.sync();
-    phase2(p, lds);
-#endif
-#endif
-    grid.sync();
-#if PM & 32
-    phase3(p, lds);
-#if DUP & 32
-    grid.sync();
-    phase3(p, lds);
-#endif
-#endif
-    grid.sync();
-#if PM & 64
+    grid.sync();
+    phase2(p, lds4);
+    grid.sync();
+    phase3(p, lds4);
+    grid.sync();
     phase4(p, lds);
-#endif
-    grid.sync();
-#if PM & 128
+    grid.sync();
     phase5(p, lds);
-#endif
-    grid.sync();
-#if PM & 256
+    grid.sync();
     norm_pass(p, true, (bf16_t*)(p.ws + O_H));
-#endif
-    grid.sync();
-#if PM & 512
+    grid.sync();
     phase7(p, lds);
-#endif
-    grid.sync();
-#if PM & 2048
+    grid.sync();
     phase8(p, lds);
-#endif
 }
 
 extern "C" void kernel_launch(void* const* d_in, const int* in_sizes, int n_in, void* d_out, int out_size, void* d_ws, size_t ws_size,
@@ -849,9 +817,9 @@
         int dev = 0, cus = 0, per_cu = 0;
         hipGetDevice(&dev);
         hipDeviceGetAttribute(&cus, hipDeviceAttributeMultiprocessorCount, dev);
-        hipOccupancyMaxActiveBlocksPerMultiprocessor(&per_cu, fwd_megakernel, 256, 0);
+        hipOccupancyMaxActiveBlocksPerMultiprocessor(&per_cu, fwd_megakernel, 512, 0);
         if (per_cu < 1) per_cu = 1;
-        if (per_cu > 2) per_cu = 2;
+        if (per_cu > 1) per_cu = 1;
         grid_blocks = cus * per_cu;
         if (n_in != 25 || ws_size < WS_NEED || out_size != T * D)
             fprintf(stderr, "kernel_launch: unexpected sizes n_in=%d ws=%zu out=%d\n", n_in, ws_size, out_size);
@@ -861,6 +829,6 @@
     p.out = (float*)d_out;
     p.ws = (unsigned char*)d_ws;
     void* args[] = {&p};
-    hipError_t e = hipLaunchCooperativeKernel((void*)fwd_megakernel, dim3(grid_blocks), dim3(256), args, 0, stream);
+    hipError_t e = hipLaunchCooperativeKernel((void*)fwd_megakernel, dim3(grid_blocks), dim3(512), args, 0, stream);
     if (e != hipSuccess) fprintf(stderr, "cooperative launch failed: %s (grid %d)\n", hipGetErrorString(e), grid_blocks);
 }
```

After: 6.131 ms. -6.9%, faster.
